# Kernel optimization log

Hardware: AMD Instinct MI355X
Metric: run time of the kernel (lower is better)

The kernel has to match this reference:

```python
import jax, jax.numpy as jnp
from jax import lax
import numpy as np

D_MODEL = 1024
BATCH = 8
SEQ = 8192
DEPTH = 2

GRID_W = 64
CTX_LEN = 256
N_BRANCH = 3
GLA_HEADS = 4
GLA_DK = 64
GLA_DV = 128
GLA_GATE_RANK = 16
GLA_GATE_NORM = 16.0
GLA_CHUNK = 64
MLA_HEADS = 8
MLA_Q_LORA = 256
MLA_KV_LORA = 128
MLA_NOPE = 64
MLA_ROPE = 32
MLA_DV = 64
ROPE_THETA = 10000.0
ROPE_FREQS = MLA_ROPE // 4
Q_BLOCK = 128
SC_W = 512
D_FF = 2816
NORM_EPS = 1e-6
IN_SIZES = (GLA_HEADS * GLA_DK, GLA_HEADS * GLA_DK, GLA_HEADS * GLA_DV, GLA_HEADS * GLA_DV,
            2 * GLA_GATE_RANK, MLA_Q_LORA, MLA_KV_LORA, MLA_ROPE, SC_W, SC_W, SC_W,
            N_BRANCH * D_MODEL)
IN_W = sum(IN_SIZES)


def rms_norm(x, g):
    xf = x.astype(jnp.float32)
    y = xf * lax.rsqrt(jnp.mean(xf * xf, axis=-1, keepdims=True) + NORM_EPS)
    return (y * g).astype(x.dtype)


def modulate(h, shift, scale):
    return h * (1.0 + scale) + shift


def flip(t):
    return jnp.flip(t, axis=1)


def split_proj(p):
    idx = np.cumsum(IN_SIZES)[:-1].tolist()
    return jnp.split(p, idx, axis=-1)


def dwconv3(u, w):
    L = u.shape[1]
    up = jnp.pad(u, ((0, 0), (1, 1), (0, 0)))
    return up[:, 0:L] * w[0] + up[:, 1:L + 1] * w[1] + up[:, 2:L + 2] * w[2]


def axial_rope(rows):
    row = jnp.repeat(jnp.arange(rows, dtype=jnp.float32), GRID_W)
    col = jnp.tile(jnp.arange(GRID_W, dtype=jnp.float32), rows)
    inv = ROPE_THETA ** (-jnp.arange(ROPE_FREQS, dtype=jnp.float32) / ROPE_FREQS)
    ang = jnp.stack([row[:, None] * inv, col[:, None] * inv], axis=1)
    return jnp.cos(ang), jnp.sin(ang)


def apply_rope(x, cos, sin):
    xr = x.reshape(x.shape[:-1] + (2, 2, ROPE_FREQS)).astype(jnp.float32)
    x0, x1 = xr[..., 0, :], xr[..., 1, :]
    out = jnp.stack([x0 * cos - x1 * sin, x1 * cos + x0 * sin], axis=-2)
    return out.reshape(x.shape).astype(x.dtype)


def gla_heads(t, dh):
    return t.reshape(t.shape[0], t.shape[1], GLA_HEADS, dh)


def gla_log_decay(lr, w2, b2):
    z = (lr @ w2 + b2).astype(jnp.float32)
    return gla_heads(jax.nn.log_sigmoid(z) / GLA_GATE_NORM, GLA_DK)


def gla_chunked(q, k, v, log_a, s0):
    B, L, H, DK = q.shape
    DV = v.shape[-1]
    nc = L // GLA_CHUNK
    to_chunks = lambda t: t.reshape(B, nc, GLA_CHUNK, H, t.shape[-1])
    qc, kc, vc = to_chunks(q), to_chunks(k), to_chunks(v)
    b = jnp.cumsum(to_chunks(log_a).astype(jnp.float32), axis=2)
    b_last = b[:, :, -1:]
    q_in = qc * jnp.exp(b)
    k_in = kc * jnp.exp(-b)
    k_st = kc * jnp.exp(b_last - b)
    lower = jnp.tril(jnp.ones((GLA_CHUNK, GLA_CHUNK), dtype=bool))
    a_intra = jnp.where(lower, jnp.einsum('bnihd,bnjhd->bnhij', q_in, k_in), 0.0)
    o_intra = jnp.einsum('bnhij,bnjhv->bnihv', a_intra, vc)
    u = jnp.einsum('bnjhd,bnjhv->bnhdv', k_st, vc)
    decay = jnp.exp(b_last[:, :, 0])

    def step(s, xs):
        q_n, d_n, u_n = xs
        o_n = jnp.einsum('bihd,bhdv->bihv', q_n, s)
        return d_n[..., None] * s + u_n, o_n

    s_fin, o_inter = lax.scan(step, s0.astype(jnp.float32),
                              (q_in.swapaxes(0, 1), decay.swapaxes(0, 1), u.swapaxes(0, 1)))
    o = o_intra + o_inter.swapaxes(0, 1)
    return o.reshape(B, L, H, DV).astype(v.dtype), s_fin


def gla_final_state(k, v, log_a):
    b = jnp.cumsum(log_a.astype(jnp.float32), axis=1)
    return jnp.einsum('blhd,blhv->bhdv', k * jnp.exp(b[:, -1:] - b), v)


def gla_branch(q_a, k_a, v_a, r_a, alr, lp, s_f0, s_b0):
    B, L = q_a.shape[:2]
    q = gla_heads(q_a, GLA_DK) * GLA_DK ** -0.5
    k = gla_heads(k_a, GLA_DK)
    v = gla_heads(v_a, GLA_DV)
    lr_f, lr_b = jnp.split(alr, 2, axis=-1)
    la_f = gla_log_decay(lr_f, lp['w_gk2'][0], lp['b_gk2'][0])
    la_b = gla_log_decay(lr_b, lp['w_gk2'][1], lp['b_gk2'][1])
    o_f, _ = gla_chunked(q, k, v, la_f, s_f0)
    o_b, _ = gla_chunked(flip(q), flip(k), flip(v), flip(la_b), s_b0)
    o = rms_norm(o_f + flip(o_b), lp['gla_norm_g'].reshape(GLA_HEADS, GLA_DV))
    return (o.reshape(B, L, GLA_HEADS * GLA_DV) * jax.nn.silu(r_a)) @ lp['w_br_a']


def mla_q(cq, lp, rope):
    B, L = cq.shape[:2]
    q = (rms_norm(cq, lp['mla_q_norm_g']) @ lp['w_uq']).reshape(B, L, MLA_HEADS, MLA_NOPE + MLA_ROPE)
    if rope is not None:
        q_rope = apply_rope(q[..., MLA_NOPE:], rope[0][:, None], rope[1][:, None])
        q = jnp.concatenate([q[..., :MLA_NOPE], q_rope], axis=-1)
    return q * (MLA_NOPE + MLA_ROPE) ** -0.5


def mla_kv(ckv, kr, lp, rope):
    B, L = ckv.shape[:2]
    kv = (rms_norm(ckv, lp['mla_kv_norm_g']) @ lp['w_ukv']).reshape(B, L, MLA_HEADS, MLA_NOPE + MLA_DV)
    k_nope, v = kv[..., :MLA_NOPE], kv[..., MLA_NOPE:]
    if rope is not None:
        kr = apply_rope(kr, rope[0], rope[1])
    k_rope = jnp.broadcast_to(kr[:, :, None, :], (B, L, MLA_HEADS, MLA_ROPE))
    return jnp.concatenate([k_nope, k_rope], axis=-1), v


def softmax_attend(q, k, v):
    s = jnp.einsum('bqhd,bkhd->bhqk', q, k).astype(jnp.float32)
    p = jax.nn.softmax(s, axis=-1).astype(v.dtype)
    return jnp.einsum('bhqk,bkhv->bqhv', p, v)


def blocked_attend(q, k, v):
    B, L, H, Dq = q.shape
    qb = q.reshape(B, L // Q_BLOCK, Q_BLOCK, H, Dq).swapaxes(0, 1)
    o = lax.map(lambda qq: softmax_attend(qq, k, v), qb)
    return o.swapaxes(0, 1).reshape(B, L, H, v.shape[-1])


def short_conv_branch(sb, sc, sx, lp):
    return (sb * dwconv3(sc * sx, lp['sc_w'])) @ lp['w_br_c']


def merge_branches(y_a, y_b, y_c, gates, lp):
    g_a, g_b, g_c = jnp.split(jax.nn.sigmoid(gates), N_BRANCH, axis=-1)
    return (g_a * y_a + g_b * y_b + g_c * y_c) @ lp['w_o']


def context_memory(proj_c, lp):
    _, k_a, v_a, _, alr, _, ckv, kr, _, _, _, _ = split_proj(proj_c)
    k = gla_heads(k_a, GLA_DK)
    v = gla_heads(v_a, GLA_DV)
    lr_f, lr_b = jnp.split(alr, 2, axis=-1)
    s_f = gla_final_state(k, v, gla_log_decay(lr_f, lp['w_gk2'][0], lp['b_gk2'][0]))
    s_b = gla_final_state(flip(k), flip(v), flip(gla_log_decay(lr_b, lp['w_gk2'][1], lp['b_gk2'][1])))
    k_m, v_m = mla_kv(ckv, kr, lp, None)
    return (k_m, v_m, s_f, s_b)


def latent_mixers(proj, lp, rope, mem):
    k_ctx, v_ctx, s_f, s_b = mem
    q_a, k_a, v_a, r_a, alr, cq, ckv, kr, sb, sc, sx, gates = split_proj(proj)
    y_a = gla_branch(q_a, k_a, v_a, r_a, alr, lp, s_f, s_b)
    q = mla_q(cq, lp, rope)
    k, v = mla_kv(ckv, kr, lp, rope)
    o = blocked_attend(q, jnp.concatenate([k, k_ctx], axis=1), jnp.concatenate([v, v_ctx], axis=1))
    y_b = o.reshape(o.shape[0], o.shape[1], MLA_HEADS * MLA_DV) @ lp['w_br_b']
    y_c = short_conv_branch(sb, sc, sx, lp)
    return merge_branches(y_a, y_b, y_c, gates, lp)


def context_mixers(proj_c, lp, mem):
    k_ctx, v_ctx, _, _ = mem
    q_a, k_a, v_a, r_a, alr, cq, _, _, sb, sc, sx, gates = split_proj(proj_c)
    zero = jnp.zeros((proj_c.shape[0], GLA_HEADS, GLA_DK, GLA_DV), jnp.float32)
    y_a = gla_branch(q_a, k_a, v_a, r_a, alr, lp, zero, zero)
    o = softmax_attend(mla_q(cq, lp, None), k_ctx, v_ctx)
    y_b = o.reshape(o.shape[0], o.shape[1], MLA_HEADS * MLA_DV) @ lp['w_br_b']
    y_c = short_conv_branch(sb, sc, sx, lp)
    return merge_branches(y_a, y_b, y_c, gates, lp)


def conv_ffn(h, lp):
    g = dwconv3(h @ lp['w_ffn_gate'], lp['ffn_conv_w']) + lp['ffn_conv_b']
    return (jax.nn.silu(g) * (h @ lp['w_ffn_up'])) @ lp['w_ffn_down']


def setup_inputs(seed: int = 0) -> dict:
    key = jax.random.key(seed)
    ks = iter(jax.random.split(key, 32))

    def nrm(shape, scale):
        return jax.random.normal(next(ks), shape, jnp.float32) * scale

    def gain(shape):
        return 1.0 + nrm(shape, 0.05)

    L = DEPTH
    D = D_MODEL
    return {
        'x': nrm((BATCH, SEQ, D), 1.0),
        'c': nrm((BATCH, D), 1.0),
        'ctx': nrm((BATCH, CTX_LEN, D), 1.0),
        'c_ctx': nrm((D,), 1.0),
        'w_ada': nrm((L, D, 6 * D), 0.5 * D ** -0.5),
        'b_ada': nrm((L, 6 * D), 0.02),
        'norm1_g': gain((L, D)),
        'w_in': nrm((L, D, IN_W), D ** -0.5),
        'w_gk2': nrm((L, 2, GLA_GATE_RANK, GLA_HEADS * GLA_DK), GLA_GATE_RANK ** -0.5),
        'b_gk2': nrm((L, 2, GLA_HEADS * GLA_DK), 0.1),
        'gla_norm_g': gain((L, GLA_HEADS * GLA_DV)),
        'mla_q_norm_g': gain((L, MLA_Q_LORA)),
        'w_uq': nrm((L, MLA_Q_LORA, MLA_HEADS * (MLA_NOPE + MLA_ROPE)), MLA_Q_LORA ** -0.5),
        'mla_kv_norm_g': gain((L, MLA_KV_LORA)),
        'w_ukv': nrm((L, MLA_KV_LORA, MLA_HEADS * (MLA_NOPE + MLA_DV)), MLA_KV_LORA ** -0.5),
        'sc_w': nrm((L, 3, SC_W), 3 ** -0.5),
        'w_br_a': nrm((L, GLA_HEADS * GLA_DV, D), (GLA_HEADS * GLA_DV) ** -0.5),
        'w_br_b': nrm((L, MLA_HEADS * MLA_DV, D), (MLA_HEADS * MLA_DV) ** -0.5),
        'w_br_c': nrm((L, SC_W, D), SC_W ** -0.5),
        'w_o': nrm((L, D, D), D ** -0.5),
        'norm2_g': gain((L, D)),
        'w_ffn_gate': nrm((L, D, D_FF), D ** -0.5),
        'w_ffn_up': nrm((L, D, D_FF), D ** -0.5),
        'ffn_conv_w': nrm((L, 3, D_FF), 3 ** -0.5),
        'ffn_conv_b': nrm((L, D_FF), 0.02),
        'w_ffn_down': nrm((L, D_FF, D), D_FF ** -0.5),
        'final_norm_g': gain((D,)),
    }


def reference(x, c, ctx, c_ctx, w_ada, b_ada, norm1_g, w_in, w_gk2, b_gk2, gla_norm_g,
              mla_q_norm_g, w_uq, mla_kv_norm_g, w_ukv, sc_w, w_br_a, w_br_b, w_br_c, w_o,
              norm2_g, w_ffn_gate, w_ffn_up, ffn_conv_w, ffn_conv_b, w_ffn_down, final_norm_g):
    rows = x.shape[1] // GRID_W
    rope = axial_rope(rows)
    xc = ctx
    for l in range(DEPTH):
        last = l == DEPTH - 1
        lp = {
            'w_gk2': w_gk2[l], 'b_gk2': b_gk2[l], 'gla_norm_g': gla_norm_g[l],
            'mla_q_norm_g': mla_q_norm_g[l], 'w_uq': w_uq[l],
            'mla_kv_norm_g': mla_kv_norm_g[l], 'w_ukv': w_ukv[l], 'sc_w': sc_w[l],
            'w_br_a': w_br_a[l], 'w_br_b': w_br_b[l], 'w_br_c': w_br_c[l], 'w_o': w_o[l],
            'w_ffn_gate': w_ffn_gate[l], 'w_ffn_up': w_ffn_up[l], 'ffn_conv_w': ffn_conv_w[l],
            'ffn_conv_b': ffn_conv_b[l], 'w_ffn_down': w_ffn_down[l],
        }
        mod = jax.nn.silu(c) @ w_ada[l] + b_ada[l]
        mod_c = jax.nn.silu(c_ctx) @ w_ada[l] + b_ada[l]
        sh1, sc1, g1, sh2, sc2, g2 = jnp.split(mod[:, None, :], 6, axis=-1)
# ... rest of the reference not shown
```

## Files before the change

### kernel.hip

```cpp
#include <hip/hip_runtime.h>
#include <hip/hip_cooperative_groups.h>
#include <cstdio>
#include <cstdint>
namespace cg = cooperative_groups;

typedef unsigned short u16;
typedef __attribute__((ext_vector_type(8))) short bf16x8;
typedef __attribute__((ext_vector_type(4))) float f32x4;
typedef __attribute__((ext_vector_type(16))) float f32x16;

#ifndef SINGLE_LAUNCH
#define SINGLE_LAUNCH 1
#endif

constexpr int DM = 1024, SEQ = 8192, CTXL = 256, NBATCH = 8, INW = 6592, INWP = 6656, DFF = 2816;
constexpr int C_QA = 0, C_KA = 256, C_VA = 512, C_RA = 1024, C_ALR = 1536, C_CQ = 1568, C_CKV = 1824,
              C_KR = 1952, C_SB = 1984, C_SC = 2496, C_SX = 3008, C_GATE = 3520;
constexpr int NKEY = SEQ + CTXL;
constexpr int NCHUNK = NKEY / 64;
constexpr float EPS = 1e-6f;
constexpr int LDS_BYTES = 65536 + 256;
constexpr int SLOT_OFF = 65536;
constexpr int NPH_PER = 11;
constexpr int NBG = 4;
// ... 860 lines not shown
    for (int kb = 0; kb < 2; ++kb)
#pragma unroll
      for (int e = 0; e < 16; ++e) { const float pv = __builtin_amdgcn_exp2f(sacc[kb][e]); sacc[kb][e] = pv; ps += pv; }
    l_run += ps;
#pragma unroll
    for (int kb = 0; kb < 2; ++kb)
#pragma unroll
      for (int s2 = 0; s2 < 2; ++s2) {
        const bf16x8 pfr = pack8(sacc[kb], 8 * s2);
#pragma unroll
        for (int dt = 0; dt < 2; ++dt) {
          const bf16x8 a = ld2x8((const u16*)(Vl + (32 * dt + l31) * VROW) + 32 * kb + 16 * s2 + 4 * hh);
          oacc[dt] = __builtin_amdgcn_mfma_f32_32x32x16_bf16(a, pfr, oacc[dt], 0, 0, 0);
        }
      }
    __builtin_amdgcn_sched_barrier(0);
    {
      char* nb = smem + (cur ^ 1) * BUFB;
      *(uint4*)(nb + kdst0) = kr0; *(uint4*)(nb + kdst1) = kr1; *(uint4*)(nb + kdst2) = kr2;
      *(uint4*)(nb + vdst0) = vr0; *(uint4*)(nb + vdst1) = vr1;
    }
    __syncthreads();
  }
  l_run += xor_lane<32>(l_run);
  const float inv = 1.f / l_run;
  u16* op = p.h + (size_t)RG * 512 + (size_t)(r0 + 32 * wid + l31) * 512 + h * 64;
#pragma unroll
  for (int dt = 0; dt < 2; ++dt)
#pragma unroll
    for (int gq_ = 0; gq_ < 4; ++gq_) {
      const int dv0 = 32 * dt + 8 * gq_ + 4 * hh;
      uint2 o;
      o.x = pack2(oacc[dt][4 * gq_ + 0] * inv, oacc[dt][4 * gq_ + 1] * inv);
      o.y = pack2(oacc[dt][4 * gq_ + 2] * inv, oacc[dt][4 * gq_ + 3] * inv);
      *(uint2*)(op + dv0) = o;
    }
}

__device__ void gla_out(const Params& p, int l, int it) {
  const int tid = TIDX, lane = tid & 63, wid = tid >> 6, l31 = lane & 31, hh = lane >> 5;
  const int bl = it / (NCHUNK * 4), rem = it % (NCHUNK * 4), cidx = rem >> 2, h = rem & 3;
  const int r0 = chunk_row(bl, cidx, NBG);
  u16* tiles = (u16*)smem;
  u16* vT = (u16*)(smem + 36864);
  float* part = (float*)(smem + 55296);
  {
    const int t = tid >> 2, c16 = (tid & 3) * 16;
#pragma unroll
    for (int a = 0; a < 4; ++a) {
      const u16* src = p.gq + (size_t)a * RG * 256 + (size_t)(r0 + t) * 256 + h * 64 + c16;
      const uint4 u0 = *(const uint4*)src, u1 = *(const uint4*)(src + 8);
      u16* d = tiles + a * 4608 + t * 72 + c16;
      *(uint4*)d = u0; *(uint4*)(d + 8) = u1;
    }
    const int dvc = (tid & 3) * 32;
    const u16* vp = p.proj + (size_t)(r0 + t) * INW + C_VA + h * 128 + dvc;
#pragma unroll
    for (int i = 0; i < 4; ++i) {
      const uint4 vv = *(const uint4*)(vp + i * 8);
      u16* dst = vT + (size_t)(dvc + i * 8) * 72 + t;
      dst[0] = (u16)(vv.x & 0xffff); dst[72] = (u16)(vv.x >> 16);
      dst[144] = (u16)(vv.y & 0xffff); dst[216] = (u16)(vv.y >> 16);
      dst[288] = (u16)(vv.z & 0xffff); dst[360] = (u16)(vv.z >> 16);
      dst[432] = (u16)(vv.w & 0xffff); dst[504] = (u16)(vv.w >> 16);
    }
  }
  const int itl = wid & 1, dvh = wid >> 1;
  const size_t cb = ((size_t)(bl * NCHUNK + cidx) * 4 + h) * 2;
  bf16x8 sfr[2][2][4];
#pragma unroll
  for (int dir = 0; dir < 2; ++dir)
#pragma unroll
    for (int dt = 0; dt < 2; ++dt)
#pragma unroll
      for (int s4 = 0; s4 < 4; ++s4)
        sfr[dir][dt][s4] = *(const bf16x8*)(p.ss + (cb + dir) * 8192 + (64 * dvh + 32 * dt + l31) * 64 + 16 * s4 + 8 * hh);
  __syncthreads();
  f32x16 oacc[2];
#pragma unroll
  for (int e = 0; e < 16; ++e) { oacc[0][e] = 0.f; oacc[1][e] = 0.f; }
#pragma unroll
  for (int dir = 0; dir < 2; ++dir) {
    const u16* Qt = tiles + (dir * 2) * 4608;
    const u16* Kt = tiles + (dir * 2 + 1) * 4608;
    bf16x8 qfr[4];
#pragma unroll
    for (int s = 0; s < 4; ++s) qfr[s] = *(const bf16x8*)(Qt + (32 * itl + l31) * 72 + 16 * s + 8 * hh);
    f32x16 aacc[2];
#pragma unroll
    for (int jt = 0; jt < 2; ++jt) {
#pragma unroll
      for (int e = 0; e < 16; ++e) aacc[jt][e] = 0.f;
#pragma unroll
      for (int s = 0; s < 4; ++s) {
        const bf16x8 a = *(const bf16x8*)(Kt + (32 * jt + l31) * 72 + 16 * s + 8 * hh);
        aacc[jt] = __builtin_amdgcn_mfma_f32_32x32x16_bf16(a, qfr[s], aacc[jt], 0, 0, 0);
      }
      const int i_tok = 32 * itl + l31;
#pragma unroll
      for (int e = 0; e < 16; ++e) {
        const int j_tok = 32 * jt + (e & 3) + 8 * (e >> 2) + 4 * hh;
        const bool keep = dir ? (j_tok >= i_tok) : (j_tok <= i_tok);
        if (!keep) aacc[jt][e] = 0.f;
      }
    }
#pragma unroll
    for (int dt = 0; dt < 2; ++dt) {
      const int dvrow = 64 * dvh + 32 * dt + l31;
#pragma unroll
      for (int jt = 0; jt < 2; ++jt)
#pragma unroll
        for (int s2 = 0; s2 < 2; ++s2) {
          const bf16x8 pfr = pack8(aacc[jt], 8 * s2);
          const bf16x8 a = ld2x8(vT + dvrow * 72 + 32 * jt + 16 * s2 + 4 * hh);
          oacc[dt] = __builtin_amdgcn_mfma_f32_32x32x16_bf16(a, pfr, oacc[dt], 0, 0, 0);
        }
#pragma unroll
      for (int s = 0; s < 4; ++s) {
        oacc[dt] = __builtin_amdgcn_mfma_f32_32x32x16_bf16(sfr[dir][dt][s], qfr[s], oacc[dt], 0, 0, 0);
      }
    }
  }
  float ss = 0.f;
#pragma unroll
  for (int e = 0; e < 16; ++e) ss += oacc[0][e] * oacc[0][e] + oacc[1][e] * oacc[1][e];
  ss += xor_lane<32>(ss);
  if (hh == 0) part[wid * 32 + l31] = ss;
  __syncthreads();
  const float totss = part[wid * 32 + l31] + part[(wid ^ 2) * 32 + l31];
  const float rstd = rsqrtf(totss * (1.f / 128.f) + EPS);
  const int r = r0 + 32 * itl + l31;
  const float* gam = p.in[10] + l * 512 + h * 128;
  u16* aa = p.h;
#pragma unroll
  for (int dt = 0; dt < 2; ++dt)
#pragma unroll
    for (int gq_ = 0; gq_ < 4; ++gq_) {
      const int dv0 = 64 * dvh + 32 * dt + 8 * gq_ + 4 * hh;
      const uint2 ra = *(const uint2*)(p.proj + (size_t)r * INW + C_RA + h * 128 + dv0);
      const float4 g4 = *(const float4*)(gam + dv0);
      uint2 o;
      o.x = pack2(oacc[dt][4 * gq_ + 0] * rstd * g4.x * silu_f(bflo(ra.x)), oacc[dt][4 * gq_ + 1] * rstd * g4.y * silu_f(bfhi(ra.x)));
      o.y = pack2(oacc[dt][4 * gq_ + 2] * rstd * g4.z * silu_f(bflo(ra.y)), oacc[dt][4 * gq_ + 3] * rstd * g4.w * silu_f(bfhi(ra.y)));
      *(uint2*)(aa + (size_t)r * 512 + h * 128 + dv0) = o;
    }
}

__device__ void phase_attn(const Params& p, int l, int* ctr) {
  const int nqb = (l == 1) ? 64 : 66, nck = (l == 1) ? 128 : NCHUNK;
  const int per_q = NBG * nqb;
  const int n_gla = NBG * nck * 4;
  run_q8(ctr, [=](int q_) { return per_q + ((n_gla - q_ + 7) >> 3); }, [&](int q_, int j_) {
    if (j_ < per_q) attn_item(p, ((j_ / nqb) * 8 + q_) * 66 + (j_ % nqb));
    else {
      const int gi = QA_ID(q_, j_ - per_q);
      gla_out(p, l, (gi / (nck * 4)) * (NCHUNK * 4) + gi % (nck * 4));
    }
  });
}

__device__ void phase_merge(const Params& p, int l, int* ctr) {
  const int MT = (l == 1 ? NBG * SEQ / 128 : RG / 128), NT = 16;
  const u16* wl = p.wt + (size_t)l * W_LAYER;
  run_q8(ctr, GEMM_CNT(MT, NT), [&](int q_, int j_) {
    int mt, nt; tile_order(j_, mlo(q_ + 1, MT) - mlo(q_, MT), NT, mt, nt); mt += mlo(q_, MT);
    const int tid = TIDX, lane = tid & 63, wid = tid >> 6;
    const int wr = wid >> 1, wc = wid & 1, fr = lane & 15, fq = lane >> 4;
    f32x4 macc[2][4], acc[2][4];
#pragma unroll
    for (int a = 0; a < 2; ++a)
#pragma unroll
      for (int b = 0; b < 4; ++b) { macc[a][b] = f32x4{0.f, 0.f, 0.f, 0.f}; acc[a][b] = f32x4{0.f, 0.f, 0.f, 0.f}; }
    const int srow = tid >> 3, schunk = (tid & 7) ^ ((tid >> 4) & 7);
    const size_t xo = (size_t)(mt * 128 + srow) * 512 + schunk * 8;
    const size_t wo = (size_t)(nt * 64 + srow) * 512 + schunk * 8;
    const u16* xg0 = p.h + xo;
    const u16* xg1 = p.h + (size_t)RG * 512 + xo;
    const u16* xg2 = p.uc + xo;
    const u16* wg0 = wl + W_BRA + wo;
    const u16* wg1 = wl + W_BRB + wo;
    const u16* wg2 = wl + W_BRC + wo;
    const int g = fr >> 1;
    const int lo0 = fr * 128 + ((fq ^ g) << 4), lo1 = fr * 128 + (((fq ^ g) ^ 4) << 4);
    const char* xb = smem + wr * 8192;
    const char* wb = smem + 16384 + wc * 4096;
    char* sdst = smem + tid * 16;
    const u16* gbase = p.proj + (size_t)(mt * 128 + wr * 64 + fr) * INW + C_GATE + nt * 64 + wc * 32 + fq * 4;
    uint2 gts[2][4];
#pragma unroll
    for (int wi = 0; wi < 2; ++wi)
#pragma unroll
      for (int xi = 0; xi < 4; ++xi) gts[wi][xi] = *(const uint2*)(gbase + (size_t)xi * 16 * INW + wi * 16);
    __syncthreads();
#pragma unroll
    for (int i = 0; i < 4; ++i) {
      glds16(xg0 + i * (32 * 512), sdst + i * 4096);
      if (i < 2) glds16(wg0 + i * (32 * 512), sdst + 16384 + i * 4096);
    }
    for (int kt = 0; kt < 24; ++kt) {
      asm volatile("s_waitcnt vmcnt(0)" ::: "memory");
      __syncthreads();
      const int cb = (kt & 1) * 32768;
      if (kt + 1 < 24) {
        const int nbr = (kt + 1) >> 3, ko = ((kt + 1) & 7) * 64, nb = 32768 - cb;
        const u16* xg = (nbr == 0 ? xg0 : nbr == 1 ? xg1 : xg2) + ko;
        const u16* wg = (nbr == 0 ? wg0 : nbr == 1 ? wg1 : wg2) + ko;
#pragma unroll
        for (int i = 0; i < 4; ++i) {
          glds16(xg + i * (32 * 512), sdst + nb + i * 4096);
          if (i < 2) glds16(wg + i * (32 * 512), sdst + nb + 16384 + i * 4096);
        }
      }
      bf16x8 wf[2][2], xf[2][4];
#pragma unroll
      for (int i = 0; i < 2; ++i) {
        wf[0][i] = *(const bf16x8*)(wb + cb + i * 2048 + lo0);
        wf[1][i] = *(const bf16x8*)(wb + cb + i * 2048 + lo1);
      }
#pragma unroll
      for (int i = 0; i < 4; ++i) {
        xf[0][i] = *(const bf16x8*)(xb + cb + i * 2048 + lo0);
        xf[1][i] = *(const bf16x8*)(xb + cb + i * 2048 + lo1);
      }
      __builtin_amdgcn_sched_barrier(0);
#pragma unroll
      for (int k = 0; k < 2; ++k)
#pragma unroll
        for (int wi = 0; wi < 2; ++wi)
#pragma unroll
          for (int xi = 0; xi < 4; ++xi)
            acc[wi][xi] = __builtin_amdgcn_mfma_f32_16x16x32_bf16(wf[k][wi], xf[k][xi], acc[wi][xi], 0, 0, 0);
      __builtin_amdgcn_sched_barrier(0);
      if ((kt & 7) == 7) {
        const int br = kt >> 3;
#pragma unroll
        for (int wi = 0; wi < 2; ++wi)
#pragma unroll
          for (int xi = 0; xi < 4; ++xi) {
            const uint2 gt = gts[wi][xi];
            macc[wi][xi][0] += sigmoid_f(bflo(gt.x)) * acc[wi][xi][0];
            macc[wi][xi][1] += sigmoid_f(bfhi(gt.x)) * acc[wi][xi][1];
            macc[wi][xi][2] += sigmoid_f(bflo(gt.y)) * acc[wi][xi][2];
            macc[wi][xi][3] += sigmoid_f(bfhi(gt.y)) * acc[wi][xi][3];
            acc[wi][xi] = f32x4{0.f, 0.f, 0.f, 0.f};
            if (br < 2) gts[wi][xi] = *(const uint2*)(gbase + (size_t)xi * 16 * INW + wi * 16 + (br + 1) * 1024);
          }
      }
    }
    uint2 o[2][4];
#pragma unroll
    for (int wi = 0; wi < 2; ++wi)
#pragma unroll
      for (int xi = 0; xi < 4; ++xi) {
        o[wi][xi].x = pack2(macc[wi][xi][0], macc[wi][xi][1]); o[wi][xi].y = pack2(macc[wi][xi][2], macc[wi][xi][3]);
      }
    store_tile_bf16<2>(o, p.m + (size_t)(mt * 128 + wr * 64) * DM + nt * 64 + wc * 32, DM);
  });
}

__device__ void phase_resid(const Params& p, int l, int g, int which, int* ctr) {
  const int MT = (l == 1 ? NBG * SEQ / 128 : RG / 128), NT = 8;
  const u16* wl = p.wt + (size_t)l * W_LAYER;
  const u16* X = which == 0 ? p.m : p.proj + (size_t)RG * DFF;
  const int ldx = which == 0 ? DM : DFF, K = which == 0 ? DM : DFF;
  const u16* W = wl + (which == 0 ? W_O : W_DN);
  const int goff = which == 0 ? 2048 : 5120;
  const int from_input = (which == 0 && l == 0);
  run_q8(ctr, GEMM_CNT(MT, NT), [&](int q_, int j_) {
    int mt, nt; tile_order(j_, mlo(q_ + 1, MT) - mlo(q_, MT), NT, mt, nt); mt += mlo(q_, MT);
    f32x4 acc[4][4];
    gemm_core<4>(X + (size_t)mt * 128 * ldx, ldx, W + (size_t)nt * 128 * K, K, K, acc);
    EPI_VARS
    const float* mrow = p.mod + ((size_t)l * 9 + mod_index(p, g, mt * 128)) * 6144 + goff + nt * 128 + wc_ * 64;
    __syncthreads();
    char* lb = smem + wid_ * 16384;
#pragma unroll
    for (int wi = 0; wi < 4; ++wi)
#pragma unroll
      for (int xi = 0; xi < 4; ++xi) {
        const int r = xi * 16 + fr_, c = wi * 4 + fq_;
        *(f32x4*)(lb + r * 256 + ((c ^ (r & 15)) << 4)) = acc[wi][xi];
      }
    const int c16 = lane_ & 15, rsub = lane_ >> 4;
    const float* xs = xsrc_row_ptr(p, g, mt * 128 + wr_ * 64, from_input) + nt * 128 + wc_ * 64 + c16 * 4;
    float* xd = xrow_ptr(p, g, mt * 128 + wr_ * 64) + nt * 128 + wc_ * 64 + c16 * 4;
    const float4 gv = *(const float4*)(mrow + c16 * 4);
#pragma unroll
    for (int half = 0; half < 2; ++half) {
      float4 xv[8];
#pragma unroll
      for (int it = 0; it < 8; ++it) xv[it] = *(const float4*)(xs + (size_t)((half * 8 + it) * 4 + rsub) * DM);
#pragma unroll
      for (int it = 0; it < 8; ++it) {
        const int row = (half * 8 + it) * 4 + rsub;
        const f32x4 a = *(const f32x4*)(lb + row * 256 + ((c16 ^ (row & 15)) << 4));
        float4 o;
        o.x = xv[it].x + gv.x * a[0]; o.y = xv[it].y + gv.y * a[1]; o.z = xv[it].z + gv.z * a[2]; o.w = xv[it].w + gv.w * a[3];
        *(float4*)(xd + (size_t)row * DM) = o;
      }
    }
  });
}

__device__ void phase_gu(const Params& p, int l, int* ctr) {
  const int MT = (l == 1 ? NBG * SEQ / 128 : RG / 128), NT = 44;
  const u16* W = p.wt + (size_t)l * W_LAYER + W_GU;
  run_q8(ctr, GEMM_CNT(MT, NT), [&](int q_, int j_) {
    int mt, nt; tile_order(j_, mlo(q_ + 1, MT) - mlo(q_, MT), NT, mt, nt); mt += mlo(q_, MT);
    f32x4 acc[4][4];
    gemm_core<4>(p.h + (size_t)mt * 128 * DM, DM, W + (size_t)nt * 128 * DM, DM, DM, acc);
    EPI_VARS
    u16* dst = p.proj + (nt >= 22 ? (size_t)RG * DFF : 0);
    const int nb = (nt >= 22 ? nt - 22 : nt) * 128;
    uint2 o[4][4];
#pragma unroll
    for (int wi = 0; wi < 4; ++wi)
#pragma unroll
      for (int xi = 0; xi < 4; ++xi) {
        o[wi][xi].x = pack2(acc[wi][xi][0], acc[wi][xi][1]); o[wi][xi].y = pack2(acc[wi][xi][2], acc[wi][xi][3]);
      }
    store_tile_bf16<4>(o, dst + (size_t)(mt * 128 + wr_ * 64) * DFF + nb + wc_ * 64, DFF);
  });
}

struct ActIn { uint4 g0, g1, g2, uu; float4 w0a, w0b, w1a, w1b, w2a, w2b, ba, bb; };
__device__ __forceinline__ void act_load(ActIn& a, const u16* G, const u16* UP, const float* cw, const float* cb, int r, int c0) {
  int bl, pos, isctx; rowinfo(r, NBG, bl, pos, isctx);
  const int L = isctx ? CTXL : SEQ;
  const u16* gp = G + (size_t)r * DFF + c0;
  a.g1 = *(const uint4*)gp;
  a.g0 = make_uint4(0, 0, 0, 0); a.g2 = a.g0;
  if (pos > 0) a.g0 = *(const uint4*)(gp - DFF);
  if (pos < L - 1) a.g2 = *(const uint4*)(gp + DFF);
  a.uu = *(const uint4*)(UP + (size_t)r * DFF + c0);
  a.w0a = *(const float4*)(cw + c0); a.w0b = *(const float4*)(cw + c0 + 4);
  a.w1a = *(const float4*)(cw + DFF + c0); a.w1b = *(const float4*)(cw + DFF + c0 + 4);
  a.w2a = *(const float4*)(cw + 2 * DFF + c0); a.w2b = *(const float4*)(cw + 2 * DFF + c0 + 4);
  a.ba = *(const float4*)(cb + c0); a.bb = *(const float4*)(cb + c0 + 4);
}
__device__ __forceinline__ uint4 act_compute(const ActIn& a) {
  uint4 o;
#define ACT2(G0, G1, G2, UU, W0L, W0H, W1L, W1H, W2L, W2H, BL, BH) \
  pack2(silu_f(W0L * bflo(G0) + W1L * bflo(G1) + W2L * bflo(G2) + BL) * bflo(UU), \
        silu_f(W0H * bfhi(G0) + W1H * bfhi(G1) + W2H * bfhi(G2) + BH) * bfhi(UU))
  o.x = ACT2(a.g0.x, a.g1.x, a.g2.x, a.uu.x, a.w0a.x, a.w0a.y, a.w1a.x, a.w1a.y, a.w2a.x, a.w2a.y, a.ba.x, a.ba.y);
  o.y = ACT2(a.g0.y, a.g1.y, a.g2.y, a.uu.y, a.w0a.z, a.w0a.w, a.w1a.z, a.w1a.w, a.w2a.z, a.w2a.w, a.ba.z, a.ba.w);
  o.z = ACT2(a.g0.z, a.g1.z, a.g2.z, a.uu.z, a.w0b.x, a.w0b.y, a.w1b.x, a.w1b.y, a.w2b.x, a.w2b.y, a.bb.x, a.bb.y);
  o.w = ACT2(a.g0.w, a.g1.w, a.g2.w, a.uu.w, a.w0b.z, a.w0b.w, a.w1b.z, a.w1b.w, a.w2b.z, a.w2b.w, a.bb.z, a.bb.w);
#undef ACT2
  return o;
}

__device__ void phase_act(const Params& p, int l, int* ctr) {
  const int nitems = (l == 1) ? NBG * SEQ / 8 : RG / 8;
  const float* cw = p.in[23] + (size_t)l * 3 * DFF;
  const float* cb = p.in[24] + (size_t)l * DFF;
  const u16* G = p.proj;
  u16* UP = p.proj + (size_t)RG * DFF;
  for (int it = blockIdx.x; it < nitems; it += gridDim.x) {
    const int tid = TIDX;
    for (int k = 0; k < 12; k += 2) {
      const int e0 = tid + k * 256, e1 = e0 + 256;
      const bool two = (k + 1 < 11);
      const int r0 = it * 8 + e0 / 352, c00 = (e0 % 352) * 8;
      const int r1 = it * 8 + (two ? e1 / 352 : 0), c01 = two ? (e1 % 352) * 8 : 0;
      ActIn a0, a1;
      act_load(a0, G, UP, cw, cb, r0, c00);
      act_load(a1, G, UP, cw, cb, r1, c01);
      const uint4 o0 = act_compute(a0), o1 = act_compute(a1);
      st_nt(UP + (size_t)r0 * DFF + c00, o0);
      if (two) st_nt(UP + (size_t)r1 * DFF + c01, o1);
    }
  }
}

__device__ void phase_final(const Params& p, int* ctr) {
  const int nitems = NBATCH * SEQ / 16;
  const float* gam = p.in[26];
  for (int it = blockIdx.x; it < nitems; it += gridDim.x) {
    const int lane = TIDX & 63, wid = TIDX >> 6;
    float* xr = p.out + ((size_t)it * 16 + wid * 4) * DM;
    float4 v[4][4], gg[4];
#pragma unroll
    for (int rr = 0; rr < 4; ++rr)
#pragma unroll
      for (int i = 0; i < 4; ++i) v[rr][i] = *(const float4*)(xr + (size_t)rr * DM + lane * 4 + i * 256);
#pragma unroll
    for (int i = 0; i < 4; ++i) gg[i] = *(const float4*)(gam + lane * 4 + i * 256);
#pragma unroll
    for (int rr = 0; rr < 4; ++rr) {
      float ss = 0.f;
#pragma unroll
      for (int i = 0; i < 4; ++i)
        ss += v[rr][i].x * v[rr][i].x + v[rr][i].y * v[rr][i].y + v[rr][i].z * v[rr][i].z + v[rr][i].w * v[rr][i].w;
      ss = wave_sum(ss);
      const float rstd = rsqrtf(ss * (1.f / 1024.f) + EPS);
#pragma unroll
      for (int i = 0; i < 4; ++i) {
        float4 o; o.x = v[rr][i].x * rstd * gg[i].x; o.y = v[rr][i].y * rstd * gg[i].y; o.z = v[rr][i].z * rstd * gg[i].z; o.w = v[rr][i].w * rstd * gg[i].w;
        st_nt(xr + (size_t)rr * DM + lane * 4 + i * 256, o);
      }
    }
  }
}

#define XB_TMO      128
#define XB_XCNT(j)  (256  + 64 * (j))
#define XB_XSUB(j)  (1280 + 64 * (j))
#define XB_XGEN(j)  (2304 + 64 * (j))
#define XB_TOP      3328
#define XB_TOPGEN   3392
#define XCD_BAR_WORDS 3456
#define XB_SPIN_CAP (1u << 22)
#define LAS __attribute__((address_space(3)))
__device__ __forceinline__ unsigned xb_ld(unsigned* p)              { return __hip_atomic_load(p, __ATOMIC_RELAXED, __HIP_MEMORY_SCOPE_AGENT); }
__device__ __forceinline__ unsigned xb_add(unsigned* p, unsigned v) { return __hip_atomic_fetch_add(p, v, __ATOMIC_RELAXED, __HIP_MEMORY_SCOPE_AGENT); }
__device__ __forceinline__ unsigned xb_xcc_id() { return (unsigned)__builtin_amdgcn_s_getreg((3 << 11) | 20) & 0xFu; }
#define XB_SPIN(cond, bar) do { unsigned _sp = 0; while (cond) { __builtin_amdgcn_s_sleep(1); \
    if ((++_sp & 255u) == 0u) { if (xb_ld(&(bar)[XB_TMO])) break; if (_sp > XB_SPIN_CAP) { atomicAdd(&(bar)[XB_TMO], 1u); break; } } } } while (0)
struct XcdBarrier { unsigned* bar; unsigned x; volatile LAS unsigned* st; };
__device__ __forceinline__ XcdBarrier xcd_barrier_post(unsigned* bar, volatile LAS unsigned* st) {
  XcdBarrier b; b.bar = bar; b.x = xb_xcc_id(); b.st = st;
  if (threadIdx.x == 0) (void)xb_add(&bar[XB_XCNT(b.x)], 1u);
  return b;
}
__device__ __forceinline__ void xcd_barrier_complete(unsigned* bar, unsigned x, unsigned& nloc, unsigned& nx) {
  const unsigned G = gridDim.x * gridDim.y * gridDim.z;
  unsigned sum, cnt, mine, sp = 0u;
  for (;;) {
    sum = 0u; cnt = 0u; mine = 0u;
#pragma unroll
    for (unsigned j = 0; j < 16; ++j) { const unsigned c = xb_ld(&bar[XB_XCNT(j)]); sum += c; cnt += (c > 0u) ? 1u : 0u; mine = (j == x) ? c : mine; }
    if (sum == G) break;
    __builtin_amdgcn_s_sleep(1);
    if ((++sp & 255u) == 0u) { if (xb_ld(&bar[XB_TMO])) break; if (sp > XB_SPIN_CAP) { atomicAdd(&bar[XB_TMO], 1u); break; } }
  }
  nloc = mine > 0u ? mine : 1u; nx = cnt > 0u ? cnt : 1u;
}
__device__ __forceinline__ void xcd_barrier(const XcdBarrier& b) {
  asm volatile("s_waitcnt vmcnt(0)" ::: "memory");
  __syncthreads();
  if (threadIdx.x == 0) {
    unsigned* bar = b.bar;
    __builtin_amdgcn_s_waitcnt(0);
    unsigned nloc = b.st[0], nx = b.st[1];
    if (nloc == 0u) { xcd_barrier_complete(bar, b.x, nloc, nx); b.st[0] = nloc; b.st[1] = nx; }
    const unsigned old = xb_add(&bar[XB_XSUB(b.x)], 1u);
    const unsigned gen = old / nloc;
    if (old + 1u == (gen + 1u) * nloc) {
      __builtin_amdgcn_fence(__ATOMIC_RELEASE, "agent");
      asm volatile("s_waitcnt vmcnt(0)" ::: "memory");
      const unsigned og = xb_add(&bar[XB_TOP], 1u);
      const unsigned tg = og / nx;
      if (og + 1u == (tg + 1u) * nx) xb_add(&bar[XB_TOPGEN], 1u);
      else XB_SPIN(xb_ld(&bar[XB_TOPGEN]) == tg, bar);
      __builtin_amdgcn_fence(__ATOMIC_ACQUIRE, "agent");
      xb_add(&bar[XB_XGEN(b.x)], 1u);
      asm volatile("s_waitcnt vmcnt(0)" ::: "memory");
    } else {
      XB_SPIN(xb_ld(&bar[XB_XGEN(b.x)]) == gen, bar);
      __builtin_amdgcn_fence(__ATOMIC_ACQUIRE, "agent");
      asm volatile("s_waitcnt vmcnt(0)" ::: "memory");
    }
  }
  __syncthreads();
}

__device__ void run_phase(const Params& p, int ph, int* ctr) {
  if (ph == 0) { phase0(p, ctr); return; }
  if (ph == NPHASES - 1) { phase_final(p, ctr); return; }
  const int idx = ph - 1, lg = idx / NPH_PER, sub = idx % NPH_PER;
  const int g = lg / 2, l = lg % 2;
  switch (sub) {
    case 0: phase_norm(p, l, g, 0, ctr); break;
    case 1: phase_proj(p, l, ctr, lg == 0); break;
    case 2: phase_postproj(p, l, ctr); break;
    case 3: phase_qkv(p, l, ctr); break;
    case 4: phase_attn(p, l, ctr); break;
    case 5: phase_merge(p, l, ctr); break;
    case 6: phase_resid(p, l, g, 0, ctr); break;
    case 7: phase_norm(p, l, g, 1, ctr); break;
    case 8: phase_gu(p, l, ctr); break;
    case 9: phase_act(p, l, ctr); break;
    default: phase_resid(p, l, g, 1, ctr); break;
  }
}

__global__ void __launch_bounds__(256, 2) mega_kernel(KArgs ka, int ph_lo, int ph_hi, int coop) {
  Params p;
#pragma unroll
  for (int i = 0; i < 27; ++i) p.in[i] = ka.in[i];
  p.out = ka.out;
  char* ws = ka.ws;
  p.ctr = (int*)(ws + O_CTR); p.mod = (float*)(ws + O_MOD); p.rope = (float*)(ws + O_ROPE); p.xc = (float*)(ws + O_XC);
  p.rstdq = (float*)(ws + O_RSQ); p.rstdkv = (float*)(ws + O_RSKV); p.dec = (float*)(ws + O_DEC); p.wt = (u16*)(ws + O_WT);
  p.proj = (u16*)(ws + O_PROJ); p.h = (u16*)(ws + O_H); p.m = (u16*)(ws + O_M); p.q = (u16*)(ws + O_Q);
  p.kf = (u16*)(ws + O_KF); p.vt = (u16*)(ws + O_VT); p.uc = (u16*)(ws + O_UC); p.gq = (u16*)(ws + O_GQ);
  p.ss = (u16*)(ws + O_SS);
  volatile LAS unsigned* st = (volatile LAS unsigned*)(smem + SLOT_OFF + 64);
  if (threadIdx.x == 0) { st[0] = 0u; st[1] = 0u; }
  __syncthreads();
  XcdBarrier xb;
  xb.bar = (unsigned*)(ws + O_BAR); xb.x = 0; xb.st = st;
  if (coop) xb = xcd_barrier_post((unsigned*)(ws + O_BAR), st);
  for (int ph = ph_lo; ph < ph_hi; ++ph) {
#ifdef PROBE_MASK
    const int nrep = (ph > 0 && ph < NPHASES - 1 && ((PROBE_MASK >> ((ph - 1) % NPH_PER)) & 1)) ? 2 : 1;
#else
    const int nrep = 1;
#endif
    for (int rep = 0; rep < nrep; ++rep) {
      if (rep) xcd_barrier(xb);
      run_phase(p, ph, p.ctr + rep * 512 + ph * 8);
    }
    if (coop && ph + 1 < ph_hi) {
      if (ph == ph_lo) cg::this_grid().sync();
      else xcd_barrier(xb);
    }
  }
}

static inline size_t align_up(size_t v) { return (v + 255) & ~(size_t)255; }

extern "C" void kernel_launch(void* const* d_in, const int* in_sizes, int n_in, void* d_out, int out_size,
                              void* d_ws, size_t ws_size, hipStream_t stream) {
  static int grid_blocks = 0;
  if (!grid_blocks) {
    int dev = 0, cus = 0, per_cu = 0;
    hipGetDevice(&dev);
    hipDeviceGetAttribute(&cus, hipDeviceAttributeMultiprocessorCount, dev);
    hipFuncSetAttribute((const void*)mega_kernel, hipFuncAttributeMaxDynamicSharedMemorySize, LDS_BYTES);
    hipOccupancyMaxActiveBlocksPerMultiprocessor(&per_cu, (const void*)mega_kernel, 256, LDS_BYTES);
    if (per_cu < 1) per_cu = 1;
    if (per_cu > 2) per_cu = 2;
    grid_blocks = cus * per_cu;
  }
  KArgs p{};
  for (int i = 0; i < 27; ++i) p.in[i] = (const float*)d_in[i];
  p.out = (float*)d_out;
  p.ws = (char*)d_ws;
  if (ws_size < WS_END) { fprintf(stderr, "workspace too small: %zu < %zu\n", ws_size, (size_t)WS_END); return; }
  hipMemsetAsync((char*)d_ws + O_CTR, 0, 4096 + XCD_BAR_BYTES, stream);
#if SINGLE_LAUNCH
  int lo = 0, hi = NPHASES, coop = 1;
  void* args[] = {&p, &lo, &hi, &coop};
  hipError_t e = hipLaunchCooperativeKernel((const void*)mega_kernel, dim3(grid_blocks), dim3(256), args, LDS_BYTES, stream);
  if (e != hipSuccess) fprintf(stderr, "cooperative launch failed: %s (grid %d)\n", hipGetErrorString(e), grid_blocks);
#else
  for (int ph = 0; ph < NPHASES; ++ph)
    hipLaunchKernelGGL(mega_kernel, dim3(grid_blocks), dim3(256), LDS_BYTES, stream, p, ph, ph + 1, 0);
#endif
}
```

Baseline: 13.39 ms.

## Split FFN gate/up GEMM and fuse conv-SiLU activation into up-projection epilogue

The combined gate+up GEMM phase is split in two. The first phase computes only the gate projection. The second computes the up projection and, in its epilogue, stages the tile in LDS, reads neighbouring gate rows, and applies the depthwise conv3, SiLU and multiply before writing the activated result. This removes the standalone activation pass and the global write and read of the up-projection tensor. The cost is extra gate reads with halo rows inside the GEMM epilogue, and one phase now does two smaller GEMMs instead of one larger one.

```diff
diff --git a/kernel.hip b/kernel.hip
--- a/kernel.hip
+++ b/kernel.hip
@@ -1186,16 +1186,14 @@
   });
 }
 
-__device__ void phase_gu(const Params& p, int l, int* ctr) {
-  const int MT = (l == 1 ? NBG * SEQ / 128 : RG / 128), NT = 44;
+__device__ void phase_gate(const Params& p, int l, int* ctr) {
+  const int MT = (l == 1 ? NBG * SEQ / 128 : RG / 128), NT = 22;
   const u16* W = p.wt + (size_t)l * W_LAYER + W_GU;
   run_q8(ctr, GEMM_CNT(MT, NT), [&](int q_, int j_) {
     int mt, nt; tile_order(j_, mlo(q_ + 1, MT) - mlo(q_, MT), NT, mt, nt); mt += mlo(q_, MT);
     f32x4 acc[4][4];
     gemm_core<4>(p.h + (size_t)mt * 128 * DM, DM, W + (size_t)nt * 128 * DM, DM, DM, acc);
     EPI_VARS
-    u16* dst = p.proj + (nt >= 22 ? (size_t)RG * DFF : 0);
-    const int nb = (nt >= 22 ? nt - 22 : nt) * 128;
     uint2 o[4][4];
 #pragma unroll
     for (int wi = 0; wi < 4; ++wi)
@@ -1203,7 +1201,7 @@
       for (int xi = 0; xi < 4; ++xi) {
         o[wi][xi].x = pack2(acc[wi][xi][0], acc[wi][xi][1]); o[wi][xi].y = pack2(acc[wi][xi][2], acc[wi][xi][3]);
       }
-    store_tile_bf16<4>(o, dst + (size_t)(mt * 128 + wr_ * 64) * DFF + nb + wc_ * 64, DFF);
+    store_tile_bf16<4>(o, p.proj + (size_t)(mt * 128 + wr_ * 64) * DFF + nt * 128 + wc_ * 64, DFF);
   });
 }
 
@@ -1235,27 +1233,58 @@
   return o;
 }
 
-__device__ void phase_act(const Params& p, int l, int* ctr) {
-  const int nitems = (l == 1) ? NBG * SEQ / 8 : RG / 8;
+__device__ void phase_upact(const Params& p, int l, int* ctr) {
+  const int MT = (l == 1 ? NBG * SEQ / 128 : RG / 128), NT = 22;
+  const u16* W = p.wt + (size_t)l * W_LAYER + W_GU + (size_t)DFF * 1024;
   const float* cw = p.in[23] + (size_t)l * 3 * DFF;
   const float* cb = p.in[24] + (size_t)l * DFF;
   const u16* G = p.proj;
-  u16* UP = p.proj + (size_t)RG * DFF;
-  for (int it = blockIdx.x; it < nitems; it += gridDim.x) {
-    const int tid = TIDX;
-    for (int k = 0; k < 12; k += 2) {
-      const int e0 = tid + k * 256, e1 = e0 + 256;
-      const bool two = (k + 1 < 11);
-      const int r0 = it * 8 + e0 / 352, c00 = (e0 % 352) * 8;
-      const int r1 = it * 8 + (two ? e1 / 352 : 0), c01 = two ? (e1 % 352) * 8 : 0;
-      ActIn a0, a1;
-      act_load(a0, G, UP, cw, cb, r0, c00);
-      act_load(a1, G, UP, cw, cb, r1, c01);
-      const uint4 o0 = act_compute(a0), o1 = act_compute(a1);
-      st_nt(UP + (size_t)r0 * DFF + c00, o0);
-      if (two) st_nt(UP + (size_t)r1 * DFF + c01, o1);
-    }
-  }
+  u16* ACT = p.proj + (size_t)RG * DFF;
+  run_q8(ctr, GEMM_CNT(MT, NT), [&](int q_, int j_) {
+    int mt, nt; tile_order(j_, mlo(q_ + 1, MT) - mlo(q_, MT), NT, mt, nt); mt += mlo(q_, MT);
+    f32x4 acc[4][4];
+    gemm_core<4>(p.h + (size_t)mt * 128 * DM, DM, W + (size_t)nt * 128 * DM, DM, DM, acc);
+    EPI_VARS
+    char* lb = smem + wid_ * 8192;
+#pragma unroll
+    for (int wi = 0; wi < 4; ++wi)
+#pragma unroll
+      for (int xi = 0; xi < 4; ++xi) {
+        uint2 o; o.x = pack2(acc[wi][xi][0], acc[wi][xi][1]); o.y = pack2(acc[wi][xi][2], acc[wi][xi][3]);
+        const int r = xi * 16 + fr_, c = wi * 2 + (fq_ >> 1);
+        *(uint2*)(lb + r * 128 + ((c ^ (r & 7)) << 4) + (fq_ & 1) * 8) = o;
+      }
+    const int c8 = lane_ & 7, rsub = lane_ >> 3;
+    const int n = nt * 128 + wc_ * 64 + c8 * 8;
+    const int rowbase = mt * 128 + wr_ * 64;
+    int bl, pos0, isctx; rowinfo(rowbase, NBG, bl, pos0, isctx);
+    const int L = isctx ? CTXL : SEQ;
+    ActIn a;
+    a.w0a = *(const float4*)(cw + n); a.w0b = *(const float4*)(cw + n + 4);
+    a.w1a = *(const float4*)(cw + DFF + n); a.w1b = *(const float4*)(cw + DFF + n + 4);
+    a.w2a = *(const float4*)(cw + 2 * DFF + n); a.w2b = *(const float4*)(cw + 2 * DFF + n + 4);
+    a.ba = *(const float4*)(cb + n); a.bb = *(const float4*)(cb + n + 4);
+#pragma unroll
+    for (int half = 0; half < 2; ++half) {
+      uint4 g0[4], g1[4], g2[4];
+#pragma unroll
+      for (int it = 0; it < 4; ++it) {
+        const int row = (half * 4 + it) * 8 + rsub, pos = pos0 + row;
+        const u16* gp = G + (size_t)(rowbase + row) * DFF + n;
+        g1[it] = *(const uint4*)gp;
+        g0[it] = make_uint4(0, 0, 0, 0); g2[it] = g0[it];
+        if (pos > 0) g0[it] = *(const uint4*)(gp - DFF);
+        if (pos < L - 1) g2[it] = *(const uint4*)(gp + DFF);
+      }
+#pragma unroll
+      for (int it = 0; it < 4; ++it) {
+        const int row = (half * 4 + it) * 8 + rsub;
+        a.g0 = g0[it]; a.g1 = g1[it]; a.g2 = g2[it];
+        a.uu = *(const uint4*)(lb + row * 128 + ((c8 ^ (row & 7)) << 4));
+        st_nt(ACT + (size_t)(rowbase + row) * DFF + n, act_compute(a));
+      }
+    }
+  });
 }
 
 __device__ void phase_final(const Params& p, int* ctr) {
@@ -1364,8 +1393,8 @@
     case 5: phase_merge(p, l, ctr); break;
     case 6: phase_resid(p, l, g, 0, ctr); break;
     case 7: phase_norm(p, l, g, 1, ctr); break;
-    case 8: phase_gu(p, l, ctr); break;
-    case 9: phase_act(p, l, ctr); break;
+    case 8: phase_gate(p, l, ctr); break;
+    case 9: phase_upact(p, l, ctr); break;
     default: phase_resid(p, l, g, 1, ctr); break;
   }
 }
```

After: 13.27 ms. No clear change (-0.9%).
